# Optimization experiments

Hardware: AMD Instinct MI355X
Metric: run time of the kernel (lower is better)

The kernel has to match this reference:

```python
"""Hybrid diffusion / flow-matching backbone: 2 interleaved layers over latent tokens with a context prefix.

Layer i uses token mixer (i mod 2): 0 = differential attention (Diff-Transformer) with 2-D axial rotary
positions on the latent grid; 1 = FNet-style Fourier mixing over 8 channel groups. Every layer is followed
by a dense SwiGLU FFN. Every sub-layer uses sandwich RMSNorm (pre and post) with adaLN shift/scale/gate from
SiLU(c) (latent tokens) or SiLU(c_ctx) (context tokens) through the layer's linear map.
Context tokens share the trunk weights, read only context tokens, carry no position; latent queries attend
in one softmax to all latent keys plus all context keys.

Inputs:  x (BATCH, SEQ, D_MODEL), c (BATCH, D_MODEL), ctx (BATCH, CTX_LEN, D_MODEL), c_ctx (D_MODEL,), weights.
Output:  latent stream (BATCH, SEQ, D_MODEL).
"""
import math
import jax, jax.numpy as jnp
from jax import lax

D_MODEL = 2048
BATCH = 4
SEQ = 4096
DEPTH = 2

GRID_W = 64
CTX_LEN = 256
N_MIXERS = 2
N_ATTN_LAYERS = (DEPTH + N_MIXERS - 1) // N_MIXERS
N_FOURIER_LAYERS = DEPTH // N_MIXERS
HEAD_DIM = 64
VALUE_DIM = 2 * HEAD_DIM
N_HEADS = D_MODEL // VALUE_DIM
Q_WIDTH = N_HEADS * 2 * HEAD_DIM
ATTN_WIDTH = N_HEADS * VALUE_DIM
ATTN_SCALE = HEAD_DIM ** -0.5
Q_BLOCK = 128
ROPE_THETA = 10000.0
ROPE_FREQS = HEAD_DIM // 4
FOURIER_GROUPS = 8
FOURIER_WIDTH = D_MODEL
FOURIER_GROUP_DIM = FOURIER_WIDTH // FOURIER_GROUPS
FFN_HIDDEN = ((8 * D_MODEL // 3 + 255) // 256) * 256
RMS_EPS = 1e-6


def rms_norm(x, g):
    xf = x.astype(jnp.float32)
    y = xf * lax.rsqrt(jnp.mean(xf * xf, axis=-1, keepdims=True) + RMS_EPS)
    return (y * g.astype(jnp.float32)).astype(x.dtype)


def ada_params(cond, w_mod, b_mod):
    m = jax.nn.silu(cond) @ w_mod + b_mod
    return jnp.split(m[..., None, :], 6, axis=-1)


def modulate(h, shift, scale):
    return h * (1.0 + scale) + shift


def axial_rope_tables(n_tokens):
    rows_count = n_tokens // GRID_W
    row = jnp.repeat(jnp.arange(rows_count), GRID_W)
    col = jnp.tile(jnp.arange(GRID_W), rows_count)
    inv_freq = ROPE_THETA ** (-jnp.arange(ROPE_FREQS, dtype=jnp.float32) / ROPE_FREQS)
    ang = jnp.stack([row[:, None] * inv_freq, col[:, None] * inv_freq], axis=1)
    return jnp.cos(ang), jnp.sin(ang)


def apply_axial_rope(x, cos, sin):
    xs = x.reshape(x.shape[:-1] + (2, 2, ROPE_FREQS))
    xa, xb = xs[..., 0, :], xs[..., 1, :]
    c = cos[None, :, None, None].astype(x.dtype)
    s = sin[None, :, None, None].astype(x.dtype)
    out = jnp.stack([xa * c - xb * s, xb * c + xa * s], axis=-2)
    return out.reshape(x.shape)


def diff_attention(h_lat, h_ctx, w_qkv, w_o, lam, subln_g, lambda_init, cos, sin, with_ctx_queries):
    B, N, _ = h_lat.shape
    Lc = h_ctx.shape[1]
    lf = lam.astype(jnp.float32)
    lam_full = jnp.exp(jnp.sum(lf[0] * lf[1])) - jnp.exp(jnp.sum(lf[2] * lf[3])) + lambda_init

    q_l, k_l, v_l = jnp.split(h_lat @ w_qkv, [Q_WIDTH, 2 * Q_WIDTH], axis=-1)
    q_l = apply_axial_rope(q_l.reshape(B, N, N_HEADS, 2, HEAD_DIM), cos, sin)
    k_l = apply_axial_rope(k_l.reshape(B, N, N_HEADS, 2, HEAD_DIM), cos, sin)
    v_l = v_l.reshape(B, N, N_HEADS, VALUE_DIM)
    k_c, v_c = jnp.split(h_ctx @ w_qkv[:, Q_WIDTH:], 2, axis=-1)
    k_c = k_c.reshape(B, Lc, N_HEADS, 2, HEAD_DIM)
    v_c = v_c.reshape(B, Lc, N_HEADS, VALUE_DIM)
    k_all = jnp.concatenate([k_l, k_c], axis=1)
    v_all = jnp.concatenate([v_l, v_c], axis=1)

    def attend(q, k, v):
        s = jnp.einsum('bqhcd,bkhcd->bhcqk', q, k).astype(jnp.float32) * ATTN_SCALE
        p = jax.nn.softmax(s, axis=-1)
        a = (p[:, :, 0] - lam_full * p[:, :, 1]).astype(v.dtype)
        o = jnp.einsum('bhqk,bkhe->bqhe', a, v)
        o = rms_norm(o, subln_g) * (1.0 - lambda_init)
        return o.reshape(o.shape[0], o.shape[1], ATTN_WIDTH)

    n_blocks = N // Q_BLOCK
    q_blocks = q_l.reshape(B, n_blocks, Q_BLOCK, N_HEADS, 2, HEAD_DIM).swapaxes(0, 1)
    o_l = lax.map(lambda qb: attend(qb, k_all, v_all), q_blocks)
    y_l = o_l.swapaxes(0, 1).reshape(B, N, ATTN_WIDTH) @ w_o
    y_c = None
    if with_ctx_queries:
        q_c = (h_ctx @ w_qkv[:, :Q_WIDTH]).reshape(B, Lc, N_HEADS, 2, HEAD_DIM)
        y_c = attend(q_c, k_c, v_c) @ w_o
    return y_l, y_c


def fourier_mix(h, w_in, w_out):
    B, N, _ = h.shape
    u = (h @ w_in).reshape(B, N, FOURIER_GROUPS, FOURIER_GROUP_DIM).astype(jnp.float32)
    f = jnp.fft.fft2(u, axes=(1, 3), norm='ortho').real
    return f.astype(h.dtype).reshape(B, N, FOURIER_WIDTH) @ w_out


def swiglu(h, w_gu, w_down):
    g, u = jnp.split(h @ w_gu, 2, axis=-1)
    return (jax.nn.silu(g) * u) @ w_down


def setup_inputs(seed: int = 0) -> dict:
    key = jax.random.key(seed)
    ks = jax.random.split(key, 16)
    nrm = jax.random.normal
    D = D_MODEL
    return {
        'x': nrm(ks[0], (BATCH, SEQ, D), jnp.float32),
        'c': nrm(ks[1], (BATCH, D), jnp.float32),
        'ctx': nrm(ks[2], (BATCH, CTX_LEN, D), jnp.float32),
        'c_ctx': nrm(ks[3], (D,), jnp.float32),
        'mod_w': nrm(ks[4], (DEPTH, D, 6 * D), jnp.float32) * (0.5 * D ** -0.5),
        'mod_b': 0.01 * nrm(ks[5], (DEPTH, 6 * D), jnp.float32),
        'norm_g': 1.0 + 0.05 * nrm(ks[6], (DEPTH, 4, D), jnp.float32),
        'ffn_w_gu': nrm(ks[7], (DEPTH, D, 2 * FFN_HIDDEN), jnp.float32) * D ** -0.5,
        'ffn_w_down': nrm(ks[8], (DEPTH, FFN_HIDDEN, D), jnp.float32) * FFN_HIDDEN ** -0.5,
        'attn_w_qkv': nrm(ks[9], (N_ATTN_LAYERS, D, 2 * Q_WIDTH + ATTN_WIDTH), jnp.float32) * D ** -0.5,
        'attn_w_o': nrm(ks[10], (N_ATTN_LAYERS, ATTN_WIDTH, D), jnp.float32) * ATTN_WIDTH ** -0.5,
        'attn_lambda': 0.1 * nrm(ks[11], (N_ATTN_LAYERS, 4, HEAD_DIM), jnp.float32),
        'attn_subln_g': 1.0 + 0.05 * nrm(ks[12], (N_ATTN_LAYERS, VALUE_DIM), jnp.float32),
        'four_w_in': nrm(ks[13], (N_FOURIER_LAYERS, D, FOURIER_WIDTH), jnp.float32) * D ** -0.5,
        'four_w_out': nrm(ks[14], (N_FOURIER_LAYERS, FOURIER_WIDTH, D), jnp.float32) * FOURIER_WIDTH ** -0.5,
    }


def reference(x, c, ctx, c_ctx, mod_w, mod_b, norm_g, ffn_w_gu, ffn_w_down, attn_w_qkv, attn_w_o,
              attn_lambda, attn_subln_g, four_w_in, four_w_out):
    n_tokens = x.shape[1]
    cos, sin = axial_rope_tables(n_tokens)
    x_c = ctx
    last_ctx_reader = max(i for i in range(DEPTH) if i % N_MIXERS == 0)
    for i in range(DEPTH):
        j = i // N_MIXERS
        is_attn = (i % N_MIXERS) == 0
        ctx_update = i < last_ctx_reader
        need_h_c = ctx_update or (is_attn and i <= last_ctx_reader)
        g = norm_g[i]
        sh1, sc1, gt1, sh2, sc2, gt2 = ada_params(c, mod_w[i], mod_b[i])
        h_l = modulate(rms_norm(x, g[0]), sh1, sc1)
        if need_h_c:
            csh1, csc1, cgt1, csh2, csc2, cgt2 = ada_params(c_ctx, mod_w[i], mod_b[i])
            h_c = modulate(rms_norm(x_c, g[0]), csh1, csc1)
        if is_attn:
            lambda_init = 0.8 - 0.6 * math.exp(-0.3 * i)
            y_l, y_c = diff_attention(h_l, h_c, attn_w_qkv[j], attn_w_o[j], attn_lambda[j], attn_subln_g[j],
                                      lambda_init, cos, sin, ctx_update)
        else:
            y_l = fourier_mix(h_l, four_w_in[j], four_w_out[j])
            y_c = fourier_mix(h_c, four_w_in[j], four_w_out[j]) if ctx_update else None
        x = x + gt1 * rms_norm(y_l, g[1])
        x = x + gt2 * rms_norm(swiglu(modulate(rms_norm(x, g[2]), sh2, sc2), ffn_w_gu[i], ffn_w_down[i]), g[3])
        if ctx_update:
            x_c = x_c + cgt1 * rms_norm(y_c, g[1])
            x_c = x_c + cgt2 * rms_norm(swiglu(modulate(rms_norm(x_c, g[2]), csh2, csc2), ffn_w_gu[i], ffn_w_down[i]), g[3])
    return x
```

## Files before the change

kernel.hip:

```cpp
#include <hip/hip_runtime.h>
#include <hip/hip_cooperative_groups.h>
#include <cstdio>
#include <cstdint>
namespace cg = cooperative_groups;

#define LAS __attribute__((address_space(3)))
typedef unsigned short bf16_t;
typedef short bf16x8 __attribute__((ext_vector_type(8)));
typedef short s16x4 __attribute__((ext_vector_type(4)));
typedef float f32x4 __attribute__((ext_vector_type(4)));
typedef float f32x2 __attribute__((ext_vector_type(2)));
typedef float f32x16 __attribute__((ext_vector_type(16)));
typedef unsigned u32x4 __attribute__((ext_vector_type(4)));
typedef unsigned u32x2 __attribute__((ext_vector_type(2)));

constexpr int D = 2048, NB = 4, SEQ = 4096, M = NB * SEQ, LC = 256, MC = NB * LC, MT = M + MC;
constexpr int NH = 16, HD = 64, VD = 128, NQKV = 6144, FF = 5632, NGU = 2 * FF, SK = SEQ + LC;
constexpr float RMS_EPS = 1e-6f;
constexpr float QSCALE = 0.125f * 1.4426950408889634f;

constexpr size_t MiB = 1u << 20;
constexpr size_t WS_ADA = 1 * MiB;
constexpr size_t WS_ROPE = 1 * MiB + 768 * 1024;
constexpr size_t WS_D1 = 2 * MiB;
constexpr size_t WS_D2 = 2 * MiB + 64 * 1024;
constexpr size_t WS_CS2 = 2 * MiB + 192 * 1024;
constexpr size_t WS_TW = 2 * MiB + 448 * 1024;
constexpr size_t WS_WQKV = 3 * MiB;
constexpr size_t WS_WO = 27 * MiB;
constexpr size_t WS_WIN = 35 * MiB;
constexpr size_t WS_WOUT = 43 * MiB;
constexpr size_t WS_WGU = 51 * MiB;
constexpr size_t WS_WDN = 139 * MiB;
constexpr size_t WS_HB = 183 * MiB;
constexpr size_t WS_YB = 251 * MiB;
constexpr size_t WS_R = 315 * MiB;
constexpr size_t WS_Q = WS_R;
constexpr size_t WS_K = WS_R + 64 * MiB;
constexpr size_t WS_V = WS_R + 132 * MiB;
constexpr size_t WS_O = WS_R + 200 * MiB;
constexpr size_t WS_HID = WS_R;
constexpr size_t WS_U = WS_R + 200 * MiB;
constexpr size_t WS_A2 = WS_R;
constexpr size_t WS_X = WS_R + 128 * MiB;
constexpr size_t WS_F = WS_R;
constexpr size_t WS_END = WS_R + 264 * MiB;

constexpr int LDS_BYTES = 147456;

__device__ __forceinline__ unsigned cvt_pk_bf16(float lo, float hi) { unsigned r; asm volatile("v_cvt_pk_bf16_f32 %0, %1, %2" : "=v"(r) : "v"(lo), "v"(hi)); return r; }
__device__ __forceinline__ float bf2f(unsigned short b) { return __uint_as_float(((unsigned)b) << 16); }
__device__ __forceinline__ float bflo(unsigned w) { return __uint_as_float(w << 16); }
__device__ __forceinline__ float bfhi(unsigned w) { return __uint_as_float(w & 0xffff0000u); }
__device__ __forceinline__ float wave_sum(float v) {
#pragma unroll
    for (int o = 1; o < 64; o <<= 1) v += __shfl_xor(v, o);
    return v;
}
__device__ __forceinline__ float silu_f(float v) { return v / (1.f + __expf(-v)); }

namespace pg8 {
constexpr int BM = 256, BK = 64, HALF = 128, HTB = HALF * BK * 2, NXCD = 8, WGM = 8;
__host__ __device__ __forceinline__ int lds_byte(int r, int c) { const int st = (r >> 4) * 2 + (c >> 5), rr = r & 15, cc = c & 31, ob = rr * 64 + cc * 2; return st * 1024 + (ob ^ (((ob >> 9) & 1) << 5)); }
__host__ __device__ __forceinline__ void stage_rc(int b, int& R, int& C) { const int st = b / 1024, sb = b % 1024, swz = sb ^ (((sb >> 9) & 1) << 5); R = (st >> 1) * 16 + swz / 64; C = (st & 1) * 32 + (swz % 64) / 2; }
__host__ __device__ __forceinline__ int perm32(int rho) { const int n = rho >> 4, i = rho & 15; return 8 * (i >> 2) + 4 * n + (i & 3); }

struct Unit { int pm, pn; size_t aoff, boff, coff; };
struct Gemm { const bf16_t* A; const bf16_t* Bt; int lda, ldb, K; };

__device__ __forceinline__ void swz_order(int L, int nM, int nN, int& pm, int& pn) {
    const int nwg = nM * nN; int wgid = L;
    { const int q = nwg / NXCD, r = nwg % NXCD, xcd = wgid % NXCD, off = wgid / NXCD; wgid = (xcd < r ? xcd * (q + 1) : r * (q + 1) + (xcd - r) * q) + off; }
    const int nig = WGM * nN, gid = wgid / nig, fm = gid * WGM, gsz = (nM - fm) < WGM ? (nM - fm) : WGM;
    pm = fm + ((wgid % nig) % gsz); pn = (wgid % nig) / gsz;
}

template <class Epi, class Sched>
__device__ __forceinline__ void gemm_phase(LAS unsigned char* lds, const Gemm g, const Sched& S, const Epi& E) {
    int tid = threadIdx.x; asm volatile("" : "+v"(tid));
    const int wid = __builtin_amdgcn_readfirstlane(tid >> 6), lane = tid & 63, wr = wid >> 2, wc = wid & 3, fr = lane & 15, fq = lane >> 4;
    int nt = g.K / BK; asm volatile("" : "+s"(nt));
    unsigned voffA[2], voffB[2];
#pragma unroll
    for (int i = 0; i < 2; ++i) { int R, C; stage_rc(tid * 16 + i * 8192, R, C); const int Rb = (R & ~31) + perm32(R & 31);
        voffA[i] = (unsigned)(R * g.lda + C) * 2u; voffB[i] = (unsigned)(Rb * g.ldb + C) * 2u; }
    const size_t kstep = (size_t)(BK * 2);
    const size_t hstepA = (size_t)HALF * g.lda * 2, hstepB = (size_t)HALF * g.ldb * 2;
    const unsigned ldsw = (unsigned)wid * 1024u;
    const int aoff = lds_byte(wr * 64 + fr, fq * 8), boff = lds_byte(wc * 32 + fr, fq * 8);
#define PG8_SA(b, h) (((b) * 2 + (h)) * HTB)
#define PG8_SB(b, h) ((4 + (b) * 2 + (h)) * HTB)
#define PG8_STAGE(bufoff, gbase, voff) do { _Pragma("unroll") for (int _i = 0; _i < 2; ++_i) \
        __builtin_amdgcn_global_load_lds((const unsigned*)((const char*)(gbase) + (voff)[_i]), (LAS unsigned*)(lds + (bufoff) + ldsw + _i * 8192), 16, 0, 0); } while (0)
#define PG8_LDA(dst, b, h) do { _Pragma("unroll") for (int m = 0; m < 4; ++m) _Pragma("unroll") for (int k = 0; k < 2; ++k) dst[m][k] = *(const LAS bf16x8*)(lds + PG8_SA(b, h) + aoff + m * 2048 + k * 1024); } while (0)
#define PG8_LDB(dst, b, h) do { _Pragma("unroll") for (int n = 0; n < 2; ++n) _Pragma("unroll") for (int k = 0; k < 2; ++k) dst[n][k] = *(const LAS bf16x8*)(lds + PG8_SB(b, h) + boff + n * 2048 + k * 1024); } while (0)
#define PG8_MMA(ai, bj, At, Bt) do { __builtin_amdgcn_s_setprio(1); _Pragma("unroll") for (int m = 0; m < 4; ++m) _Pragma("unroll") for (int n = 0; n < 2; ++n) _Pragma("unroll") for (int k = 0; k < 2; ++k) \
        acc[ai][bj][m][n] = __builtin_amdgcn_mfma_f32_16x16x32_bf16(Bt[n][k], At[m][k], acc[ai][bj][m][n], 0, 0, 0); __builtin_amdgcn_s_setprio(0); } while (0)
#define PG8_WAIT_V(n) asm volatile("s_waitcnt vmcnt(" #n ")" ::: "memory")
#define PG8_WAIT_L(n) asm volatile("s_waitcnt lgkmcnt(" #n ")" ::: "memory")
#define PG8_BAR __builtin_amdgcn_s_barrier()
#define PG8_SCHED __builtin_amdgcn_sched_barrier(0)
    Unit cur, nxt; int ui = 0;
    if (!S.next(0, cur)) return;
    f32x4 acc[2][2][4][2];
#pragma unroll
    for (int a = 0; a < 2; ++a)
#pragma unroll
        for (int b = 0; b < 2; ++b)
#pragma unroll
            for (int m = 0; m < 4; ++m)
#pragma unroll
                for (int n = 0; n < 2; ++n) acc[a][b][m][n] = (f32x4){0.f, 0.f, 0.f, 0.f};
    bf16x8 At[4][2], B0[2][2], B1[2][2];
    const char* cA = (const char*)g.A + cur.aoff; const char* cB = (const char*)g.Bt + cur.boff;
    PG8_STAGE(PG8_SB(0, 0), cB, voffB); PG8_STAGE(PG8_SB(0, 1), cB + hstepB, voffB); PG8_STAGE(PG8_SA(0, 0), cA, voffA); PG8_STAGE(PG8_SA(0, 1), cA + hstepA, voffA);
    if (wr == 1) PG8_BAR;
    PG8_WAIT_V(2); PG8_BAR;
    PG8_STAGE(PG8_SB(1, 0), cB + kstep, voffB); PG8_STAGE(PG8_SA(1, 0), cA + kstep, voffA); PG8_STAGE(PG8_SB(1, 1), cB + hstepB + kstep, voffB);
    PG8_WAIT_V(6); PG8_BAR;
    for (;;) {
        const bool has_next = S.next(ui + 1, nxt);
        const char* nA = has_next ? (const char*)g.A + nxt.aoff : cA; const char* nB = has_next ? (const char*)g.Bt + nxt.boff : cB;
        for (int t = 0; t < nt; t += 2) {
            const bool last = (t == nt - 2);
            const char* a1 = cA + (size_t)(t + 1) * kstep;
            const char* a2 = last ? nA : cA + (size_t)(t + 2) * kstep; const char* b2 = last ? nB : cB + (size_t)(t + 2) * kstep;
            const char* a3 = a2 + kstep; const char* b3 = b2 + kstep;
            PG8_LDB(B0, 0, 0); PG8_LDB(B1, 0, 1); PG8_SCHED; PG8_LDA(At, 0, 0); PG8_STAGE(PG8_SA(1, 1), a1 + hstepA, voffA);
            PG8_WAIT_V(8); PG8_WAIT_L(0); PG8_BAR; PG8_MMA(0, 0, At, B0); PG8_MMA(0, 1, At, B1); PG8_BAR; PG8_SCHED;
            PG8_LDA(At, 0, 1); PG8_STAGE(PG8_SB(0, 0), b2, voffB); PG8_STAGE(PG8_SB(0, 1), b2 + hstepB, voffB); PG8_STAGE(PG8_SA(0, 0), a2, voffA);
            PG8_WAIT_V(8); PG8_WAIT_L(0); PG8_BAR; PG8_MMA(1, 0, At, B0); PG8_MMA(1, 1, At, B1); PG8_BAR; PG8_SCHED;
            PG8_LDB(B0, 1, 0); PG8_LDB(B1, 1, 1); PG8_SCHED; PG8_LDA(At, 1, 0); PG8_STAGE(PG8_SA(0, 1), a2 + hstepA, voffA);
            PG8_WAIT_V(8); PG8_WAIT_L(0); PG8_BAR; PG8_MMA(0, 0, At, B0); PG8_MMA(0, 1, At, B1); PG8_BAR; PG8_SCHED;
            PG8_LDA(At, 1, 1); PG8_STAGE(PG8_SB(1, 0), b3, voffB); PG8_STAGE(PG8_SB(1, 1), b3 + hstepB, voffB); PG8_STAGE(PG8_SA(1, 0), a3, voffA);
            PG8_WAIT_V(8); PG8_WAIT_L(0); PG8_BAR; PG8_MMA(1, 0, At, B0); PG8_MMA(1, 1, At, B1); PG8_BAR; PG8_SCHED;
        }
        if (wr == 0) PG8_BAR;
        { int t2 = threadIdx.x; asm volatile("" : "+v"(t2)); const int fr2 = t2 & 15, fq2 = (t2 >> 4) & 3;
          E(acc, cur, wr, wc, fr2, fq2); }
        if (!has_next) break;
#pragma unroll
        for (int a = 0; a < 2; ++a)
#pragma unroll
            for (int b = 0; b < 2; ++b)
#pragma unroll
                for (int m = 0; m < 4; ++m)
#pragma unroll
                    for (int n = 0; n < 2; ++n) acc[a][b][m][n] = (f32x4){0.f, 0.f, 0.f, 0.f};
        cur = nxt; cA = nA; cB = nB; ++ui;
        if (wr == 1) PG8_BAR;
    }
    PG8_WAIT_V(0);
    PG8_BAR;
#undef PG8_SA
#undef PG8_SB
#undef PG8_STAGE
#undef PG8_LDA
#undef PG8_LDB
#undef PG8_MMA
#undef PG8_WAIT_V
#undef PG8_WAIT_L
#undef PG8_BAR
#undef PG8_SCHED
}

struct SchedStd {
    int nM, nN, G, c, lda, ldb, ldc;
    __device__ __forceinline__ bool next(int i, Unit& u) const {
        const int L = i * G + c; if (L >= nM * nN) return false;
        swz_order(L, nM, nN, u.pm, u.pn);
        u.aoff = (size_t)u.pm * BM * lda * 2; u.boff = (size_t)u.pn * BM * ldb * 2; u.coff = (size_t)u.pm * BM * ldc + (size_t)u.pn * BM; return true;
    }
};
struct SchedQKV {
    int G, c;
    __device__ __forceinline__ bool next(int i, Unit& u) const {
        const int L = i * G + c; if (L >= 1536 + 64) return false;
        if (L < 1536) swz_order(L, 64, 24, u.pm, u.pn); else { const int l2 = L - 1536; u.pm = 64 + (l2 & 3); u.pn = 8 + (l2 >> 2); }
        u.aoff = (size_t)u.pm * BM * D * 2; u.boff = (size_t)u.pn * BM * D * 2; u.coff = 0; return true;
    }
};
struct SchedInT {
    int G, c;
    __device__ __forceinline__ bool next(int i, Unit& u) const {
        const int L = i * G + c; if (L >= 512) return false;
        swz_order(L, 8, 64, u.pm, u.pn);
        u.aoff = (size_t)u.pm * BM * D * 2; u.boff = (size_t)u.pn * BM * D * 2;
        u.coff = ((size_t)((u.pn >> 4) * D + u.pm * BM)) * SEQ + (u.pn & 15) * BM; return true;
    }
};
struct SchedCols {
    int G, c, nU, ldb;
    __device__ __forceinline__ bool next(int i, Unit& u) const {
        const int L = i * G + c; if (L >= nU) return false;
        size_t z = 0; asm volatile("" : "+s"(z));
        u.pm = 0; u.pn = L; u.aoff = z; u.boff = (size_t)L * BM * ldb * 2; u.coff = 0; return true;
    }
};
struct SchedChan {
    int G, c;
    __device__ __forceinline__ bool next(int i, Unit& u) const {
        const int L = i * G + c; if (L >= 512) return false;
        u.pm = L >> 3; u.pn = L & 7;
        size_t z = 0; asm volatile("" : "+s"(z));
        u.aoff = ((size_t)u.pm * BM * 4096 + u.pn * 512) * 2; u.boff = z; u.coff = (size_t)u.pm * BM * D + u.pn * BM; return true;
    }
};

struct EpiPlain {
    bf16_t* O; int ldc;
    __device__ __forceinline__ void operator()(const f32x4 (&acc)[2][2][4][2], const Unit& u, int wr, int wc, int fr, int fq) const {
        bf16_t* base = O + u.coff + (size_t)(wr * 64 + fr) * ldc + wc * 32 + 8 * fq;
#pragma unroll
        for (int ai = 0; ai < 2; ++ai)
#pragma unroll
            for (int m = 0; m < 4; ++m) { bf16_t* rowp = base + (size_t)(ai * HALF + m * 16) * ldc;
#pragma unroll
                for (int bj = 0; bj < 2; ++bj) { const f32x4 v0 = acc[ai][bj][m][0], v1 = acc[ai][bj][m][1];
                    u32x4 w; w.x = cvt_pk_bf16(v0[0], v0[1]); w.y = cvt_pk_bf16(v0[2], v0[3]); w.z = cvt_pk_bf16(v1[0], v1[1]); w.w = cvt_pk_bf16(v1[2], v1[3]);
                    *(u32x4*)(rowp + bj * HALF) = w; } }
    }
};
struct EpiSwiGLU {
    bf16_t* O;
    __device__ __forceinline__ void operator()(const f32x4 (&acc)[2][2][4][2], const Unit& u, int wr, int wc, int fr, int fq) const {
        bf16_t* base = O + (size_t)(u.pm * BM + wr * 64 + fr) * FF + u.pn * 128 + wc * 32 + 8 * fq;
#pragma unroll
        for (int ai = 0; ai < 2; ++ai)
#pragma unroll
            for (int m = 0; m < 4; ++m) { bf16_t* rowp = base + (size_t)(ai * HALF + m * 16) * FF;
                float o[8];
#pragma unroll
                for (int n = 0; n < 2; ++n)
#pragma unroll
                    for (int j = 0; j < 4; ++j) { const float gv = acc[ai][0][m][n][j], uv = acc[ai][1][m][n][j];
                        o[n * 4 + j] = gv * uv * __builtin_amdgcn_rcpf(1.f + __builtin_amdgcn_exp2f(-1.4426950408889634f * gv)); }
                u32x4 w; w.x = cvt_pk_bf16(o[0], o[1]); w.y = cvt_pk_bf16(o[2], o[3]); w.z = cvt_pk_bf16(o[4], o[5]); w.w = cvt_pk_bf16(o[6], o[7]);
                *(u32x4*)rowp = w; }
    }
};
struct EpiFft1 {
    bf16_t* A2; const f32x2* tw;
    __device__ __forceinline__ void operator()(const f32x4 (&acc)[2][2][4][2], const Unit& u, int wr, int wc, int fr, int fq) const {
#pragma unroll
        for (int bj = 0; bj < 2; ++bj) { const int gcol = u.pn * 8 + 4 * bj + wc, b = gcol >> 11, col = gcol & 2047;
#pragma unroll
            for (int m = 0; m < 4; ++m) { const int k1 = 16 * m + fr; float re[8], im[8];
#pragma unroll
                for (int n = 0; n < 2; ++n)
#pragma unroll
                    for (int j = 0; j < 4; ++j) { const int r = 2 * (8 * fq + 4 * n + j) + wr; const f32x2 t = tw[k1 * r];
                        const float ar = acc[0][bj][m][n][j], ai = acc[1][bj][m][n][j];
                        re[n * 4 + j] = ar * t.x + ai * t.y; im[n * 4 + j] = ai * t.x - ar * t.y; }
                bf16_t* dst = A2 + (((size_t)(b * 32 + (k1 >> 1)) * D + col) * 256) + (k1 & 1) * 128 + wr * 32 + 8 * fq;
                u32x4 w; w.x = cvt_pk_bf16(re[0], re[1]); w.y = cvt_pk_bf16(re[2], re[3]); w.z = cvt_pk_bf16(re[4], re[5]); w.w = cvt_pk_bf16(re[6], re[7]);
                *(u32x4*)dst = w;
                w.x = cvt_pk_bf16(im[0], im[1]); w.y = cvt_pk_bf16(im[2], im[3]); w.z = cvt_pk_bf16(im[4], im[5]); w.w = cvt_pk_bf16(im[6], im[7]);
                *(u32x4*)(dst + 64) = w; } }
    }
};
struct EpiFft2 {
    bf16_t* X;
    __device__ __forceinline__ void operator()(const f32x4 (&acc)[2][2][4][2], const Unit& u, int wr, int wc, int fr, int fq) const {
        const int bk = u.pn >> 3, b = bk >> 5, k1p = bk & 31, gq = u.pn & 7;
#pragma unroll
        for (int ai = 0; ai < 2; ++ai)
#pragma unroll
            for (int m = 0; m < 4; ++m) { const int k2 = 16 * m + fr, tok = b * SEQ + 2 * k1p + ai + 64 * k2;
                bf16_t* rowp = X + (size_t)tok * 4096 + gq * 512 + wr * 256 + wc * 32 + 8 * fq;
#pragma unroll
                for (int bj = 0; bj < 2; ++bj) { const f32x4 v0 = acc[ai][bj][m][0], v1 = acc[ai][bj][m][1];
                    u32x4 w; w.x = cvt_pk_bf16(v0[0], v0[1]); w.y = cvt_pk_bf16(v0[2], v0[3]); w.z = cvt_pk_bf16(v1[0], v1[1]); w.w = cvt_pk_bf16(v1[2], v1[3]);
                    *(u32x4*)(rowp + bj * HALF) = w; } }
    }
};
struct EpiQKV {
    bf16_t *Q, *K, *V; const float* rope;
    __device__ __forceinline__ void operator()(const f32x4 (&acc)[2][2][4][2], const Unit& u, int wr, int wc, int fr, int fq) const {
        const int sec = u.pn >> 3, h0 = (u.pn & 7) * 2;
        const bool latent = u.pm < 64;
        const int b = latent ? (u.pm >> 4) : (u.pm - 64);
        const int tok0 = (latent ? (u.pm & 15) * 256 : SEQ) + wr * 64 + fr;
        const int cm = wc >> 1, axis = wc & 1;
#pragma unroll
        for (int ai = 0; ai < 2; ++ai)
#pragma unroll
            for (int m = 0; m < 4; ++m) {
                const int tok = tok0 + ai * HALF + m * 16;
                f32x4 c4 = {1.f, 1.f, 1.f, 1.f}, s4 = {0.f, 0.f, 0.f, 0.f};
                if (sec < 2 && latent) { const int pos = axis ? (tok & 63) : (tok >> 6); c4 = *(const f32x4*)(rope + pos * 16 + 4 * fq); s4 = *(const f32x4*)(rope + 1024 + pos * 16 + 4 * fq); }
#pragma unroll
                for (int bj = 0; bj < 2; ++bj) {
                    const int h = h0 + bj;
                    f32x4 v0 = acc[ai][bj][m][0], v1 = acc[ai][bj][m][1];
                    bf16_t* dst;
                    if (sec < 2) {
                        const f32x4 a = v0 * c4 - v1 * s4, bb = v1 * c4 + v0 * s4; v0 = a; v1 = bb;
                        if (sec == 0) { v0 = v0 * QSCALE; v1 = v1 * QSCALE; dst = Q + ((size_t)(((b * NH + h) * 2 + cm) * SEQ + tok)) * HD + axis * 32 + 8 * fq; }
                        else dst = K + ((size_t)(((b * NH + h) * 2 + cm) * SK + tok)) * HD + axis * 32 + 8 * fq;
                    } else dst = V + ((size_t)((b * NH + h) * SK + tok)) * VD + wc * 32 + 8 * fq;
                    u32x4 w; w.x = cvt_pk_bf16(v0[0], v0[1]); w.y = cvt_pk_bf16(v0[2], v0[3]); w.z = cvt_pk_bf16(v1[0], v1[1]); w.w = cvt_pk_bf16(v1[2], v1[3]);
                    *(u32x4*)dst = w;
                }
            }
    }
};
}

namespace att {
constexpr int NT = SK / 64;
constexpr int STG = 32768;
constexpr int XCH = 0, OST = 65536, SUBG = 120 * 1024, LAMO = SUBG + 512;
__device__ __forceinline__ int crow(int r, int hi) { return (r & 3) + 8 * (r >> 2) + 4 * hi; }
__device__ __forceinline__ float xhalf(float v) { return __shfl_xor(v, 32); }

__device__ __forceinline__ void attn_unit(int b, int h, int qb, const bf16_t* Q, const bf16_t* K, const bf16_t* V, bf16_t* O, LAS unsigned char* lds) {
    int tid = threadIdx.x; asm volatile("" : "+v"(tid));
    const int lane = tid & 63, r32 = lane & 31, hi = lane >> 5; const int wid = __builtin_amdgcn_readfirstlane(tid >> 6);
    const int cm = wid >> 2, wq = wid & 3;
    const bf16_t* Qp = Q + ((size_t)(((b * NH + h) * 2 + cm) * SEQ + qb * 128 + wq * 32 + r32)) * HD + hi * 8;
    const bf16_t* K0g = K + ((size_t)((b * NH + h) * 2) * SK) * HD + (size_t)(tid & 63) * HD + (tid >> 6) * 8;
    const bf16_t* K1g = K0g + (size_t)SK * HD;
    const bf16_t* Vg = V + (size_t)((b * NH + h) * SK) * VD;
    const bf16_t* Vg0 = Vg + (size_t)((((tid >> 6) & 3) * 16) + ((tid >> 2) & 15)) * VD + (tid >> 8) * 32 + (tid & 3) * 8;
    const bf16_t* Vg1 = Vg0 + 64;
    bf16x8 qr[4];
#pragma unroll
    for (int d0 = 0; d0 < 4; ++d0) qr[d0] = *(const bf16x8*)(Qp + d0 * 16);
    u32x4 sk0, sk1, sv0, sv1;
    sk0 = *(const u32x4*)K0g; sk1 = *(const u32x4*)K1g; sv0 = *(const u32x4*)Vg0; sv1 = *(const u32x4*)Vg1;
    *(LAS u32x4*)(lds + tid * 16) = sk0; *(LAS u32x4*)(lds + 8192 + tid * 16) = sk1;
    *(LAS u32x4*)(lds + 16384 + tid * 16) = sv0; *(LAS u32x4*)(lds + 16384 + 8192 + tid * 16) = sv1;
    f32x16 o[4];
#pragma unroll
    for (int e = 0; e < 4; ++e) o[e] = (f32x16){};
    float mrun = -1e30f, lsum = 0.f;
    const int kro = cm * 8192 + hi * 1024 + r32 * 16;
    const int vro = 16384 + ((lane >> 4) & 1) * 32 + (lane & 3) * 8 + (4 * hi + ((lane & 15) >> 2)) * 64;
    __syncthreads();
    for (int t = 0; t < NT; ++t) {
        LAS unsigned char* st = lds + (t & 1) * STG;
        if (t + 1 < NT) { const size_t ko = (size_t)(t + 1) * 64 * HD, vo = (size_t)(t + 1) * 64 * VD;
            sk0 = *(const u32x4*)(K0g + ko); sk1 = *(const u32x4*)(K1g + ko); sv0 = *(const u32x4*)(Vg0 + vo); sv1 = *(const u32x4*)(Vg1 + vo); }
        f32x16 p0 = (f32x16){}, p1 = (f32x16){};
#pragma unroll
        for (int d0 = 0; d0 < 4; ++d0) {
            const bf16x8 k0 = *(const LAS bf16x8*)(st + kro + d0 * 2048);
            const bf16x8 k1 = *(const LAS bf16x8*)(st + kro + d0 * 2048 + 512);
            p0 = __builtin_amdgcn_mfma_f32_32x32x16_bf16(k0, qr[d0], p0, 0, 0, 0);
            p1 = __builtin_amdgcn_mfma_f32_32x32x16_bf16(k1, qr[d0], p1, 0, 0, 0);
        }
        float mx = fmaxf(p0[0], p1[0]);
#pragma unroll
        for (int i = 1; i < 16; ++i) mx = fmaxf(mx, fmaxf(p0[i], p1[i]));
        mx = fmaxf(mx, xhalf(mx));
        if (__any(mx > mrun)) {
            const float mn = fmaxf(mrun, mx), al = __builtin_amdgcn_exp2f(mrun - mn);
            mrun = mn; lsum *= al;
#pragma unroll
            for (int e = 0; e < 4; ++e)
#pragma unroll
                for (int i = 0; i < 16; ++i) o[e][i] *= al;
        }
        float ls = 0.f;
#pragma unroll
        for (int i = 0; i < 16; ++i) { p0[i] = __builtin_amdgcn_exp2f(p0[i] - mrun); p1[i] = __builtin_amdgcn_exp2f(p1[i] - mrun); ls += p0[i] + p1[i]; }
        lsum += ls;
        bf16x8 pa[4];
#pragma unroll
        for (int s = 0; s < 2; ++s) {
            u32x4 w0, w1;
            w0.x = cvt_pk_bf16(p0[8 * s + 0], p0[8 * s + 1]); w0.y = cvt_pk_bf16(p0[8 * s + 2], p0[8 * s + 3]); w0.z = cvt_pk_bf16(p0[8 * s + 4], p0[8 * s + 5]); w0.w = cvt_pk_bf16(p0[8 * s + 6], p0[8 * s + 7]);
            w1.x = cvt_pk_bf16(p1[8 * s + 0], p1[8 * s + 1]); w1.y = cvt_pk_bf16(p1[8 * s + 2], p1[8 * s + 3]); w1.z = cvt_pk_bf16(p1[8 * s + 4], p1[8 * s + 5]); w1.w = cvt_pk_bf16(p1[8 * s + 6], p1[8 * s + 7]);
            pa[s] = __builtin_bit_cast(bf16x8, w0); pa[2 + s] = __builtin_bit_cast(bf16x8, w1);
        }
#pragma unroll
        for (int eb = 0; eb < 4; ++eb)
#pragma unroll
            for (int ks = 0; ks < 4; ++ks) {
                const s16x4 lo = __builtin_bit_cast(s16x4, __builtin_amdgcn_ds_read_tr16_b64_v4i16((LAS s16x4*)(st + vro + eb * 4096 + ks * 1024)));
                const s16x4 hh = __builtin_bit_cast(s16x4, __builtin_amdgcn_ds_read_tr16_b64_v4i16((LAS s16x4*)(st + vro + eb * 4096 + ks * 1024 + 512)));
                const bf16x8 vf = (bf16x8){lo[0], lo[1], lo[2], lo[3], hh[0], hh[1], hh[2], hh[3]};
                o[eb] = __builtin_amdgcn_mfma_f32_32x32x16_bf16(vf, pa[ks], o[eb], 0, 0, 0);
            }
        if (t + 1 < NT) { LAS unsigned char* sn = lds + ((t + 1) & 1) * STG;
            *(LAS u32x4*)(sn + tid * 16) = sk0; *(LAS u32x4*)(sn + 8192 + tid * 16) = sk1;
            *(LAS u32x4*)(sn + 16384 + tid * 16) = sv0; *(LAS u32x4*)(sn + 16384 + 8192 + tid * 16) = sv1; }
        __syncthreads();
    }
    const float linv = 1.f / (lsum + xhalf(lsum));
    LAS float* xch = (LAS float*)(lds + XCH) + wq * 64 * 64 + lane;
    if (cm == 1) {
#pragma unroll
        for (int e = 0; e < 4; ++e)
#pragma unroll
            for (int i = 0; i < 16; ++i) xch[(e * 16 + i) * 64] = o[e][i] * linv;
    }
    __syncthreads();
    if (cm == 0) {
        const float lam = *(const LAS float*)(lds + LAMO);
        float ss = 0.f;
#pragma unroll
        for (int e = 0; e < 4; ++e)
#pragma unroll
            for (int i = 0; i < 16; ++i) { const float v = o[e][i] * linv - lam * xch[(e * 16 + i) * 64]; o[e][i] = v; ss += v * v; }
        ss += xhalf(ss);
        const float rn = __builtin_amdgcn_rsqf(ss * (1.f / VD) + RMS_EPS);
        const LAS float* sg = (const LAS float*)(lds + SUBG);
        LAS unsigned char* stg = lds + OST + wq * (32 * 272);
#pragma unroll
        for (int e = 0; e < 4; ++e)
#pragma unroll
            for (int i4 = 0; i4 < 4; ++i4) { const int e0 = 32 * e + 8 * i4 + 4 * hi;
                const f32x4 g4 = *(const LAS f32x4*)(sg + e0);
                u32x2 w; w.x = cvt_pk_bf16(o[e][4 * i4] * rn * g4[0], o[e][4 * i4 + 1] * rn * g4[1]); w.y = cvt_pk_bf16(o[e][4 * i4 + 2] * rn * g4[2], o[e][4 * i4 + 3] * rn * g4[3]);
                *(LAS u32x2*)(stg + r32 * 272 + e0 * 2) = w; }
        asm volatile("s_waitcnt lgkmcnt(0)" ::: "memory");
        bf16_t* Ow = O + ((size_t)(b * SEQ + qb * 128 + wq * 32)) * D + h * VD;
#pragma unroll
        for (int it = 0; it < 8; ++it) { const int id = it * 64 + lane, row = id >> 4, ch = id & 15;
            const u32x4 v = *(const LAS u32x4*)(stg + row * 272 + ch * 16);
            *(u32x4*)(Ow + (size_t)row * D + ch * 8) = v; }
    }
    __syncthreads();
}
}

#ifndef PH_MASK
#define PH_MASK 0xFFFFFFu
#endif
#ifndef REP_ATT
#define REP_ATT 1
#endif
#ifndef REP_P0
#define REP_P0 1
#endif
#define PH(k) if constexpr ((PH_MASK >> (k)) & 1u)
struct Args {
    const float *x, *c, *ctx, *c_ctx, *mod_w, *mod_b, *norm_g, *w_gu, *w_dn, *w_qkv, *w_o, *lam, *subg, *w_in, *w_out;
    float* out; unsigned char* ws;
};

__device__ __forceinline__ void transpose_item(const float* W, int K, int Nsrc, int Ndst, bf16_t* WT, int mode, LAS float* scr, int item, int lane) {
    const int nblk = Ndst / 32, kb = item / nblk, nb = item % nblk, k0 = 64 * kb, n0 = 32 * nb, i = lane & 31;
    int src;
    if (mode == 1 && n0 < 4096) src = n0 + ((i >> 2) & 1) * 16 + ((i >> 3) & 3) * 4 + (i & 3);
    else if (mode == 2) { const int tile = n0 >> 8, r0 = n0 & 255; src = (r0 < 128 ? tile * 128 + r0 : FF + tile * 128 + r0 - 128) + i; }
    else src = n0 + i;
#pragma unroll 8
    for (int q = 0; q < 32; ++q) { const int kk = 2 * q + (lane >> 5); scr[kk * 33 + i] = W[(size_t)(k0 + kk) * Nsrc + src]; }
    asm volatile("s_waitcnt lgkmcnt(0)" ::: "memory");
    const int c = lane & 7;
#pragma unroll
    for (int j = 0; j < 4; ++j) { const int n = (lane >> 3) + 8 * j; const LAS float* s = scr + (8 * c) * 33 + n;
        u32x4 o; o.x = cvt_pk_bf16(s[0 * 33], s[1 * 33]); o.y = cvt_pk_bf16(s[2 * 33], s[3 * 33]); o.z = cvt_pk_bf16(s[4 * 33], s[5 * 33]); o.w = cvt_pk_bf16(s[6 * 33], s[7 * 33]);
        *(u32x4*)(WT + (size_t)(n0 + n) * K + k0 + 8 * c) = o; }
    asm volatile("s_waitcnt lgkmcnt(0)" ::: "memory");
}

__device__ __forceinline__ void row_op(int lane, const bf16_t* y, const float* xin, const float* gate, const float* gy, float* xout,
                                       const float* gh, const float* sh, const float* sc, bf16_t* hb) {
    asm volatile("" : "+v"(lane));
    f32x4 v[8];
#pragma unroll
    for (int j = 0; j < 8; ++j) v[j] = *(const f32x4*)(xin + j * 256 + lane * 4);
    if (y) {
        u32x2 yw[8]; float ss = 0.f;
#pragma unroll
        for (int j = 0; j < 8; ++j) { yw[j] = *(const u32x2*)(y + j * 256 + lane * 4);
            const float a = bflo(yw[j].x), b = bfhi(yw[j].x), c = bflo(yw[j].y), d = bfhi(yw[j].y); ss += (a * a + b * b) + (c * c + d * d); }
        const float ry = __builtin_amdgcn_rsqf(wave_sum(ss) * (1.f / D) + RMS_EPS);
#pragma unroll
        for (int j = 0; j < 8; ++j) { const f32x4 g4 = *(const f32x4*)(gate + j * 256 + lane * 4), w4 = *(const f32x4*)(gy + j * 256 + lane * 4);
            const f32x4 yv = {bflo(yw[j].x), bfhi(yw[j].x), bflo(yw[j].y), bfhi(yw[j].y)};
            v[j] = v[j] + g4 * (yv * ry * w4); }
#pragma unroll
        for (int j = 0; j < 8; ++j) *(f32x4*)(xout + j * 256 + lane * 4) = v[j];
    }
    if (hb) {
        float ss = 0.f;
#pragma unroll
        for (int j = 0; j < 8; ++j) ss += (v[j].x * v[j].x + v[j].y * v[j].y) + (v[j].z * v[j].z + v[j].w * v[j].w);
        const float r = __builtin_amdgcn_rsqf(wave_sum(ss) * (1.f / D) + RMS_EPS);
#pragma unroll
        for (int j = 0; j < 8; ++j) { const f32x4 g4 = *(const f32x4*)(gh + j * 256 + lane * 4), s4 = *(const f32x4*)(sh + j * 256 + lane * 4), c4 = *(const f32x4*)(sc + j * 256 + lane * 4);
            const f32x4 hv = v[j] * r * g4 * (c4 + 1.f) + s4;
            u32x2 w; w.x = cvt_pk_bf16(hv.x, hv.y); w.y = cvt_pk_bf16(hv.z, hv.w);
            *(u32x2*)(hb + j * 256 + lane * 4) = w; }
    }
}

__global__ void __launch_bounds__(512, 2) fwd_megakernel(Args a) {
    extern __shared__ __attribute__((aligned(16))) unsigned char lds_raw[];
    LAS unsigned char* lds = (LAS unsigned char*)lds_raw;
    cg::grid_group grid = cg::this_grid();
    const int tid = threadIdx.x, lane = tid & 63, wave = __builtin_amdgcn_readfirstlane(tid >> 6);
    const int G = gridDim.x, bx = blockIdx.x;
    const int gw = bx * 8 + wave, NGW = G * 8;
#define WSB ({ unsigned char* _w = a.ws; asm volatile("" : "+s"(_w)); _w; })
#define ADA ((float*)(WSB + WS_ADA))
#define ROPE ((float*)(WSB + WS_ROPE))
#define D1T ((bf16_t*)(WSB + WS_D1))
#define D2T ((bf16_t*)(WSB + WS_D2))
#define CS2 ((bf16_t*)(WSB + WS_CS2))
#define TWT ((f32x2*)(WSB + WS_TW))
#define Wqkv ((bf16_t*)(WSB + WS_WQKV))
#define Wo ((bf16_t*)(WSB + WS_WO))
#define Win ((bf16_t*)(WSB + WS_WIN))
#define Wout ((bf16_t*)(WSB + WS_WOUT))
#define Wgu ((bf16_t*)(WSB + WS_WGU))
#define Wdn ((bf16_t*)(WSB + WS_WDN))
#define HB ((bf16_t*)(WSB + WS_HB))
#define YB ((bf16_t*)(WSB + WS_YB))
#define Qb ((bf16_t*)(WSB + WS_Q))
#define Kb ((bf16_t*)(WSB + WS_K))
#define Vb ((bf16_t*)(WSB + WS_V))
#define Ob ((bf16_t*)(WSB + WS_O))
#define HID ((bf16_t*)(WSB + WS_HID))
#define Ub ((bf16_t*)(WSB + WS_U))
#define A2b ((bf16_t*)(WSB + WS_A2))
#define Xb ((bf16_t*)(WSB + WS_X))
#define Fb ((bf16_t*)(WSB + WS_F))

    for (int rep0 = 0; rep0 < REP_P0; ++rep0) {
        LAS float* sl = (LAS float*)(lds + 69632);
        LAS float* red = (LAS float*)lds;
        if (bx < 192) {
            for (int i = tid; i < 5 * D; i += 512) { const float cv = (i < 4 * D) ? a.c[i] : a.c_ctx[i - 4 * D]; sl[i] = silu_f(cv); }
            __syncthreads();
            for (int it = bx; it < 192; it += G) {
                const int layer = it / 96, n0 = (it % 96) * 128;
                const float* wp = a.mod_w + (size_t)layer * D * 6 * D + (size_t)(wave * 256) * 6 * D + n0 + lane * 2;
                float ac[5][2];
#pragma unroll
                for (int r = 0; r < 5; ++r) { ac[r][0] = 0.f; ac[r][1] = 0.f; }
#pragma unroll 8
                for (int k = 0; k < 256; ++k) { const f32x2 w = *(const f32x2*)(wp + (size_t)k * 6 * D);
#pragma unroll
                    for (int r = 0; r < 5; ++r) { const float s = sl[r * D + wave * 256 + k]; ac[r][0] += s * w.x; ac[r][1] += s * w.y; } }
#pragma unroll
                for (int r = 0; r < 5; ++r) { red[(wave * 5 + r) * 128 + lane * 2] = ac[r][0]; red[(wave * 5 + r) * 128 + lane * 2 + 1] = ac[r][1]; }
                __syncthreads();
                for (int i = tid; i < 5 * 128; i += 512) { const int r = i >> 7, cc = i & 127; float s = a.mod_b[layer * 6 * D + n0 + cc];
#pragma unroll
                    for (int w = 0; w < 8; ++w) s += red[(w * 5 + r) * 128 + cc];
                    ADA[(size_t)(layer * 5 + r) * 6 * D + n0 + cc] = s; }
                __syncthreads();
            }
        }
        __syncthreads();
        LAS float* scr = (LAS float*)(lds + wave * 8704);
        constexpr int I_QKV = 32 * 192, I_SQ = 32 * 64, I_GU = 32 * 352, I_DN = 88 * 64;
        constexpr int NITEMS = I_QKV + 3 * I_SQ + 2 * I_GU + 2 * I_DN;
        for (int it = gw; it < NITEMS; it += NGW) {
            int r = it;
            if (r < I_QKV) { transpose_item(a.w_qkv, D, NQKV, NQKV, Wqkv, 1, scr, r, lane); continue; } r -= I_QKV;
            if (r < I_SQ) { transpose_item(a.w_o, D, D, D, Wo, 0, scr, r, lane); continue; } r -= I_SQ;
            if (r < I_SQ) { transpose_item(a.w_in, D, D, D, Win, 0, scr, r, lane); continue; } r -= I_SQ;
            if (r < I_SQ) { transpose_item(a.w_out, D, D, D, Wout, 0, scr, r, lane); continue; } r -= I_SQ;
// ... 109 lines not shown
```

Baseline: 4.837 ms.

## Pipeline attention K/V loads with direct-to-LDS DMA ring and software-pipelined QK/softmax

Replaces the register-staged double buffer in the attention inner loop with a 4-slot ring that global_load_lds fills directly, prefetching K and V several tiles ahead. The loop is software-pipelined so the next tile's QK^T MFMAs interleave with the current tile's exp/convert and PV MFMAs, with sched barriers controlling the order. It also adds a swizzled K layout to cut LDS bank conflicts, lazy max rescaling with a threshold, permlane32_swap reductions, and a builtin bf16 pack conversion. The cost is more LDS use and fragile inline asm for m0 and vmcnt, and the threshold rescale lets exponents grow up to 2^8 before the running max is updated.

```diff
diff --git a/kernel.hip b/kernel.hip
--- a/kernel.hip
+++ b/kernel.hip
@@ -48,7 +48,8 @@
 
 constexpr int LDS_BYTES = 147456;
 
-__device__ __forceinline__ unsigned cvt_pk_bf16(float lo, float hi) { unsigned r; asm volatile("v_cvt_pk_bf16_f32 %0, %1, %2" : "=v"(r) : "v"(lo), "v"(hi)); return r; }
+typedef __bf16 bf16x2_t __attribute__((ext_vector_type(2)));
+__device__ __forceinline__ unsigned cvt_pk_bf16(float lo, float hi) { const f32x2 v = {lo, hi}; const bf16x2_t b = __builtin_convertvector(v, bf16x2_t); return __builtin_bit_cast(unsigned, b); }
 __device__ __forceinline__ float bf2f(unsigned short b) { return __uint_as_float(((unsigned)b) << 16); }
 __device__ __forceinline__ float bflo(unsigned w) { return __uint_as_float(w << 16); }
 __device__ __forceinline__ float bfhi(unsigned w) { return __uint_as_float(w & 0xffff0000u); }
@@ -309,86 +310,116 @@
 
 namespace att {
 constexpr int NT = SK / 64;
-constexpr int STG = 32768;
-constexpr int XCH = 0, OST = 65536, SUBG = 120 * 1024, LAMO = SUBG + 512;
-__device__ __forceinline__ int crow(int r, int hi) { return (r & 3) + 8 * (r >> 2) + 4 * hi; }
-__device__ __forceinline__ float xhalf(float v) { return __shfl_xor(v, 32); }
+constexpr int PD = 3, NS = PD + 1;
+constexpr int KSL = 16384, VSL = 16384;
+constexpr int KR = 0, VR = NS * KSL;
+constexpr int XCH = 0, OST = 65536, SUBG = 132 * 1024, LAMO = SUBG + 512;
+static_assert(VR + NS * VSL <= SUBG, "attention rings overlap the constants");
+constexpr float THR = 8.f;
+__device__ __forceinline__ float xmax(float v) { auto rr = __builtin_amdgcn_permlane32_swap(__float_as_uint(v), __float_as_uint(v), false, false); return fmaxf(__uint_as_float(rr[0]), __uint_as_float(rr[1])); }
+__device__ __forceinline__ float xsum(float v) { auto rr = __builtin_amdgcn_permlane32_swap(__float_as_uint(v), __float_as_uint(v), false, false); return __uint_as_float(rr[0]) + __uint_as_float(rr[1]); }
+#define MX3(a, b, c) __builtin_fmaxf(__builtin_fmaxf((a), (b)), (c))
 
 __device__ __forceinline__ void attn_unit(int b, int h, int qb, const bf16_t* Q, const bf16_t* K, const bf16_t* V, bf16_t* O, LAS unsigned char* lds) {
     int tid = threadIdx.x; asm volatile("" : "+v"(tid));
     const int lane = tid & 63, r32 = lane & 31, hi = lane >> 5; const int wid = __builtin_amdgcn_readfirstlane(tid >> 6);
     const int cm = wid >> 2, wq = wid & 3;
     const bf16_t* Qp = Q + ((size_t)(((b * NH + h) * 2 + cm) * SEQ + qb * 128 + wq * 32 + r32)) * HD + hi * 8;
-    const bf16_t* K0g = K + ((size_t)((b * NH + h) * 2) * SK) * HD + (size_t)(tid & 63) * HD + (tid >> 6) * 8;
+    const int kkey = tid >> 3;
+    const bf16_t* K0g = K + ((size_t)((b * NH + h) * 2) * SK) * HD + (size_t)kkey * HD + (((tid & 7) ^ ((kkey >> 1) & 7)) * 8);
     const bf16_t* K1g = K0g + (size_t)SK * HD;
-    const bf16_t* Vg = V + (size_t)((b * NH + h) * SK) * VD;
-    const bf16_t* Vg0 = Vg + (size_t)((((tid >> 6) & 3) * 16) + ((tid >> 2) & 15)) * VD + (tid >> 8) * 32 + (tid & 3) * 8;
+    const bf16_t* Vg0 = V + (size_t)((b * NH + h) * SK) * VD + (size_t)((((tid >> 6) & 3) * 16) + ((tid >> 2) & 15)) * VD + (tid >> 8) * 32 + (tid & 3) * 8;
     const bf16_t* Vg1 = Vg0 + 64;
+    const unsigned wbase = (unsigned)wid * 1024u;
+    const unsigned lds_base = (unsigned)(size_t)lds;
+#define GLDS16(gsrc, ldsoff) do { unsigned keep_; const unsigned dst_ = (unsigned)__builtin_amdgcn_readfirstlane((int)(lds_base + (ldsoff))); \
+        asm volatile("s_mov_b32 %0, m0\n\ts_mov_b32 m0, %2\n\ts_nop 0\n\tglobal_load_lds_dwordx4 %1, off\n\ts_mov_b32 m0, %0" : "=&s"(keep_) : "v"(gsrc), "s"(dst_) : "memory"); } while (0)
+#define ATT_DMAK(t, sl) do { const size_t ko_ = (size_t)(t) * 64 * HD; \
+        GLDS16(K0g + ko_, KR + (sl) * KSL + wbase); GLDS16(K1g + ko_, KR + (sl) * KSL + 8192 + wbase); } while (0)
+#define ATT_DMAV(t, sl) do { const size_t vo_ = (size_t)(t) * 64 * VD; \
+        GLDS16(Vg0 + vo_, VR + (sl) * VSL + wbase); GLDS16(Vg1 + vo_, VR + (sl) * VSL + 8192 + wbase); } while (0)
+#define ATT_WAITBAR(N) do { asm volatile("s_waitcnt vmcnt(%0)" :: "n"(N) : "memory"); __builtin_amdgcn_s_barrier(); } while (0)
+    ATT_DMAK(0, 0);
+#pragma unroll
+    for (int j = 0; j < PD; ++j) { ATT_DMAV(j, j); ATT_DMAK(j + 1, j + 1); }
     bf16x8 qr[4];
 #pragma unroll
     for (int d0 = 0; d0 < 4; ++d0) qr[d0] = *(const bf16x8*)(Qp + d0 * 16);
-    u32x4 sk0, sk1, sv0, sv1;
-    sk0 = *(const u32x4*)K0g; sk1 = *(const u32x4*)K1g; sv0 = *(const u32x4*)Vg0; sv1 = *(const u32x4*)Vg1;
-    *(LAS u32x4*)(lds + tid * 16) = sk0; *(LAS u32x4*)(lds + 8192 + tid * 16) = sk1;
-    *(LAS u32x4*)(lds + 16384 + tid * 16) = sv0; *(LAS u32x4*)(lds + 16384 + 8192 + tid * 16) = sv1;
     f32x16 o[4];
 #pragma unroll
     for (int e = 0; e < 4; ++e) o[e] = (f32x16){};
     float mrun = -1e30f, lsum = 0.f;
-    const int kro = cm * 8192 + hi * 1024 + r32 * 16;
-    const int vro = 16384 + ((lane >> 4) & 1) * 32 + (lane & 3) * 8 + (4 * hi + ((lane & 15) >> 2)) * 64;
-    __syncthreads();
-    for (int t = 0; t < NT; ++t) {
-        LAS unsigned char* st = lds + (t & 1) * STG;
-        if (t + 1 < NT) { const size_t ko = (size_t)(t + 1) * 64 * HD, vo = (size_t)(t + 1) * 64 * VD;
-            sk0 = *(const u32x4*)(K0g + ko); sk1 = *(const u32x4*)(K1g + ko); sv0 = *(const u32x4*)(Vg0 + vo); sv1 = *(const u32x4*)(Vg1 + vo); }
-        f32x16 p0 = (f32x16){}, p1 = (f32x16){};
-#pragma unroll
-        for (int d0 = 0; d0 < 4; ++d0) {
-            const bf16x8 k0 = *(const LAS bf16x8*)(st + kro + d0 * 2048);
-            const bf16x8 k1 = *(const LAS bf16x8*)(st + kro + d0 * 2048 + 512);
-            p0 = __builtin_amdgcn_mfma_f32_32x32x16_bf16(k0, qr[d0], p0, 0, 0, 0);
-            p1 = __builtin_amdgcn_mfma_f32_32x32x16_bf16(k1, qr[d0], p1, 0, 0, 0);
-        }
-        float mx = fmaxf(p0[0], p1[0]);
-#pragma unroll
-        for (int i = 1; i < 16; ++i) mx = fmaxf(mx, fmaxf(p0[i], p1[i]));
-        mx = fmaxf(mx, xhalf(mx));
-        if (__any(mx > mrun)) {
-            const float mn = fmaxf(mrun, mx), al = __builtin_amdgcn_exp2f(mrun - mn);
-            mrun = mn; lsum *= al;
-#pragma unroll
-            for (int e = 0; e < 4; ++e)
-#pragma unroll
-                for (int i = 0; i < 16; ++i) o[e][i] *= al;
-        }
-        float ls = 0.f;
-#pragma unroll
-        for (int i = 0; i < 16; ++i) { p0[i] = __builtin_amdgcn_exp2f(p0[i] - mrun); p1[i] = __builtin_amdgcn_exp2f(p1[i] - mrun); ls += p0[i] + p1[i]; }
-        lsum += ls;
-        bf16x8 pa[4];
-#pragma unroll
-        for (int s = 0; s < 2; ++s) {
-            u32x4 w0, w1;
-            w0.x = cvt_pk_bf16(p0[8 * s + 0], p0[8 * s + 1]); w0.y = cvt_pk_bf16(p0[8 * s + 2], p0[8 * s + 3]); w0.z = cvt_pk_bf16(p0[8 * s + 4], p0[8 * s + 5]); w0.w = cvt_pk_bf16(p0[8 * s + 6], p0[8 * s + 7]);
-            w1.x = cvt_pk_bf16(p1[8 * s + 0], p1[8 * s + 1]); w1.y = cvt_pk_bf16(p1[8 * s + 2], p1[8 * s + 3]); w1.z = cvt_pk_bf16(p1[8 * s + 4], p1[8 * s + 5]); w1.w = cvt_pk_bf16(p1[8 * s + 6], p1[8 * s + 7]);
-            pa[s] = __builtin_bit_cast(bf16x8, w0); pa[2 + s] = __builtin_bit_cast(bf16x8, w1);
-        }
-#pragma unroll
-        for (int eb = 0; eb < 4; ++eb)
-#pragma unroll
-            for (int ks = 0; ks < 4; ++ks) {
-                const s16x4 lo = __builtin_bit_cast(s16x4, __builtin_amdgcn_ds_read_tr16_b64_v4i16((LAS s16x4*)(st + vro + eb * 4096 + ks * 1024)));
-                const s16x4 hh = __builtin_bit_cast(s16x4, __builtin_amdgcn_ds_read_tr16_b64_v4i16((LAS s16x4*)(st + vro + eb * 4096 + ks * 1024 + 512)));
-                const bf16x8 vf = (bf16x8){lo[0], lo[1], lo[2], lo[3], hh[0], hh[1], hh[2], hh[3]};
-                o[eb] = __builtin_amdgcn_mfma_f32_32x32x16_bf16(vf, pa[ks], o[eb], 0, 0, 0);
-            }
-        if (t + 1 < NT) { LAS unsigned char* sn = lds + ((t + 1) & 1) * STG;
-            *(LAS u32x4*)(sn + tid * 16) = sk0; *(LAS u32x4*)(sn + 8192 + tid * 16) = sk1;
-            *(LAS u32x4*)(sn + 16384 + tid * 16) = sv0; *(LAS u32x4*)(sn + 16384 + 8192 + tid * 16) = sv1; }
-        __syncthreads();
-    }
-    const float linv = 1.f / (lsum + xhalf(lsum));
+    int kro4[4];
+#pragma unroll
+    for (int d0 = 0; d0 < 4; ++d0) kro4[d0] = cm * 8192 + r32 * 128 + (((2 * d0 + hi) ^ ((r32 >> 1) & 7)) * 16);
+    const int vro = VR + ((lane >> 4) & 1) * 32 + (lane & 3) * 8 + (4 * hi + ((lane & 15) >> 2)) * 64;
+#define ATT_QK(P0, P1, so) do { P0 = (f32x16){}; P1 = (f32x16){}; _Pragma("unroll") for (int d0 = 0; d0 < 4; ++d0) { \
+        const bf16x8 k0_ = *(const LAS bf16x8*)(lds + (so) + kro4[d0]); const bf16x8 k1_ = *(const LAS bf16x8*)(lds + (so) + kro4[d0] + 4096); \
+        P0 = __builtin_amdgcn_mfma_f32_32x32x16_bf16(k0_, qr[d0], P0, 0, 0, 0); P1 = __builtin_amdgcn_mfma_f32_32x32x16_bf16(k1_, qr[d0], P1, 0, 0, 0); } } while (0)
+    f32x16 pA0, pA1, pB0, pB1;
+    ATT_WAITBAR(4 * PD);
+    ATT_QK(pA0, pA1, KR);
+    float mxc;
+    { float a_ = -1e30f;
+#pragma unroll
+      for (int j = 0; j < 16; ++j) a_ = MX3(a_, pA0[j], pA1[j]);
+      mxc = xmax(a_); }
+    ATT_WAITBAR(4 * (PD - 1));
+    int sl0 = 0, sl1 = 1;
+#define SBAR() __builtin_amdgcn_sched_barrier(0)
+#define VTR(ks, eb, half) __builtin_bit_cast(s16x4, __builtin_amdgcn_ds_read_tr16_b64_v4i16((LAS s16x4*)(lds + sl0 * VSL + vro + (eb) * 4096 + (ks) * 1024 + (half) * 512)))
+#define ATT_STEP(P0, P1, N0, N1, t) do { \
+        if (__any(mxc > mrun + THR)) { const float mn_ = fmaxf(mrun, mxc), al_ = __builtin_amdgcn_exp2f(mrun - mn_); mrun = mn_; lsum *= al_; \
+            _Pragma("unroll") for (int e = 0; e < 4; ++e) _Pragma("unroll") for (int i = 0; i < 16; ++i) o[e][i] *= al_; } \
+        SBAR(); \
+        ATT_DMAK((t) + 1 + PD, sl0); ATT_DMAV((t) + PD, (sl0 == 0 ? NS - 1 : sl0 - 1)); \
+        bf16x8 kf_[8]; \
+        _Pragma("unroll") for (int d0 = 0; d0 < 4; ++d0) { kf_[2 * d0] = *(const LAS bf16x8*)(lds + KR + sl1 * KSL + kro4[d0]); kf_[2 * d0 + 1] = *(const LAS bf16x8*)(lds + KR + sl1 * KSL + kro4[d0] + 4096); } \
+        s16x4 vl_[4][4], vh_[4][4]; \
+        _Pragma("unroll") for (int eb = 0; eb < 4; ++eb) { vl_[0][eb] = VTR(0, eb, 0); vh_[0][eb] = VTR(0, eb, 1); } \
+        SBAR(); \
+        N0 = (f32x16){}; N1 = (f32x16){}; \
+        float ls_ = 0.f; unsigned w0_[8], w1_[8]; \
+        _Pragma("unroll") for (int i = 0; i < 8; ++i) { \
+            if ((i & 1) == 0) N0 = __builtin_amdgcn_mfma_f32_32x32x16_bf16(kf_[i], qr[i >> 1], N0, 0, 0, 0); \
+            else              N1 = __builtin_amdgcn_mfma_f32_32x32x16_bf16(kf_[i], qr[i >> 1], N1, 0, 0, 0); \
+            P0[2 * i] = __builtin_amdgcn_exp2f(P0[2 * i] - mrun); P0[2 * i + 1] = __builtin_amdgcn_exp2f(P0[2 * i + 1] - mrun); \
+            P1[2 * i] = __builtin_amdgcn_exp2f(P1[2 * i] - mrun); P1[2 * i + 1] = __builtin_amdgcn_exp2f(P1[2 * i + 1] - mrun); \
+            ls_ += (P0[2 * i] + P0[2 * i + 1]) + (P1[2 * i] + P1[2 * i + 1]); \
+            w0_[i] = cvt_pk_bf16(P0[2 * i], P0[2 * i + 1]); w1_[i] = cvt_pk_bf16(P1[2 * i], P1[2 * i + 1]); \
+            SBAR(); } \
+        lsum += ls_; \
+        bf16x8 pa_[4]; \
+        pa_[0] = __builtin_bit_cast(bf16x8, (u32x4){w0_[0], w0_[1], w0_[2], w0_[3]}); pa_[1] = __builtin_bit_cast(bf16x8, (u32x4){w0_[4], w0_[5], w0_[6], w0_[7]}); \
+        pa_[2] = __builtin_bit_cast(bf16x8, (u32x4){w1_[0], w1_[1], w1_[2], w1_[3]}); pa_[3] = __builtin_bit_cast(bf16x8, (u32x4){w1_[4], w1_[5], w1_[6], w1_[7]}); \
+        float mxn_ = -1e30f; \
+        _Pragma("unroll") for (int ks = 0; ks < 4; ++ks) { \
+            _Pragma("unroll") for (int eb = 0; eb < 4; ++eb) { \
+                const bf16x8 vf_ = (bf16x8){vl_[ks][eb][0], vl_[ks][eb][1], vl_[ks][eb][2], vl_[ks][eb][3], vh_[ks][eb][0], vh_[ks][eb][1], vh_[ks][eb][2], vh_[ks][eb][3]}; \
+                o[eb] = __builtin_amdgcn_mfma_f32_32x32x16_bf16(vf_, pa_[ks], o[eb], 0, 0, 0); \
+                if (ks < 3) { vl_[ks + 1][eb] = VTR(ks + 1, eb, 0); vh_[ks + 1][eb] = VTR(ks + 1, eb, 1); } \
+                mxn_ = MX3(mxn_, N0[ks * 4 + eb], N1[ks * 4 + eb]); \
+                SBAR(); } } \
+        mxc = xmax(mxn_); \
+        SBAR(); \
+        asm volatile("s_waitcnt vmcnt(%0) lgkmcnt(0)" :: "n"(4 * (PD - 1)) : "memory"); __builtin_amdgcn_s_barrier(); \
+        SBAR(); \
+        sl0 = sl1; sl1 = (sl1 == NS - 1) ? 0 : sl1 + 1; \
+    } while (0)
+    for (int t = 0; t < NT; t += 2) {
+        ATT_STEP(pA0, pA1, pB0, pB1, t);
+        ATT_STEP(pB0, pB1, pA0, pA1, t + 1);
+    }
+    asm volatile("s_waitcnt vmcnt(0)" ::: "memory"); __builtin_amdgcn_s_barrier();
+#undef SBAR
+#undef VTR
+#undef ATT_STEP
+#undef ATT_QK
+#undef ATT_DMAK
+#undef GLDS16
+#undef ATT_DMAV
+#undef ATT_WAITBAR
+    const float linv = 1.f / xsum(lsum);
     LAS float* xch = (LAS float*)(lds + XCH) + wq * 64 * 64 + lane;
     if (cm == 1) {
 #pragma unroll
@@ -404,7 +435,7 @@
         for (int e = 0; e < 4; ++e)
 #pragma unroll
             for (int i = 0; i < 16; ++i) { const float v = o[e][i] * linv - lam * xch[(e * 16 + i) * 64]; o[e][i] = v; ss += v * v; }
-        ss += xhalf(ss);
+        ss = xsum(ss);
         const float rn = __builtin_amdgcn_rsqf(ss * (1.f / VD) + RMS_EPS);
         const LAS float* sg = (const LAS float*)(lds + SUBG);
         LAS unsigned char* stg = lds + OST + wq * (32 * 272);
```

New measurement: 4.653 ms. 3.8% less time.
